# Optimization experiments

Measured on AMD Instinct MI355X. Metric: run time of the kernel, lower is better.

The kernel has to match this reference:

```python
import math
import jax, jax.numpy as jnp
from jax import lax
import numpy as np

D_MODEL = 1024
BATCH = 4
SEQ = 8192
DEPTH = 2

D_MIX = D_MODEL
HEAD_DIM = 64
M_WIDTH = D_MIX // 2
M_HEAD_DIM = 128
M_HEADS = M_WIDTH // M_HEAD_DIM
M_CHUNK = 64
CONV_W = 4
B_WIDTH = D_MIX // 4
B_HEADS = B_WIDTH // HEAD_DIM
MOBA_BLOCK = 256
MOBA_TOPK = 3
N_WIDTH = D_MIX // 4
N_HEADS = N_WIDTH // HEAD_DIM
CMP_LEN = 32
CMP_STRIDE = 16
CMP_HIDDEN = 128
SEL_BLOCK = 64
SEL_TOPK = 16
WINDOW = 512
Q_BLOCK = 64
D_FF = 4 * D_MODEL
ROPE_THETA = 500000.0
ROT_DIM = HEAD_DIM // 4
NORM_EPS = 1e-6
NEG = -1e30
BIG = 1e9

SPLITS = ((M_WIDTH,) * 4 + (M_HEADS, M_HEADS)
          + (B_WIDTH,) * 3
          + (N_WIDTH,) + (HEAD_DIM,) * 6
          + (3 * N_HEADS,))
D_IN = sum(SPLITS)
SPLIT_POINTS = tuple(int(v) for v in np.cumsum(SPLITS)[:-1])


def rmsnorm(x, g):
    xf = x.astype(jnp.float32)
    y = xf * lax.rsqrt(jnp.mean(xf * xf, axis=-1, keepdims=True) + NORM_EPS)
    return (y * g.astype(jnp.float32)).astype(x.dtype)


def partial_rope(x):
    S = x.shape[-2]
    half = ROT_DIM // 2
    inv_freq = jnp.exp(-math.log(ROPE_THETA) * jnp.arange(half, dtype=jnp.float32) * (2.0 / ROT_DIM))
    ang = jnp.arange(S, dtype=jnp.float32)[:, None] * inv_freq[None, :]
    cos, sin = jnp.cos(ang), jnp.sin(ang)
    x1, x2, rest = x[..., :half], x[..., half:ROT_DIM], x[..., ROT_DIM:]
    return jnp.concatenate([x1 * cos - x2 * sin, x2 * cos + x1 * sin, rest], axis=-1)


def causal_conv(x, w):
    S = x.shape[1]
    xp = jnp.pad(x, ((0, 0), (CONV_W - 1, 0), (0, 0)))
    return sum(xp[:, j:j + S] * w[j] for j in range(CONV_W))


def masked_softmax(s, mask):
    p = jax.nn.softmax(jnp.where(mask, s, NEG), axis=-1)
    return jnp.where(mask, p, 0.0)


def mlstm(q, k, v, o_pre, i_pre, f_pre, norm_g):
    B, S, _ = q.shape
    NC, L, H, D = S // M_CHUNK, M_CHUNK, M_HEADS, M_HEAD_DIM

    def to_chunks(t):
        return t.reshape(B, NC, L, H, D).transpose(1, 0, 3, 2, 4)

    qc, kc, vc = to_chunks(q), to_chunks(k) * (D ** -0.5), to_chunks(v)
    lf = jax.nn.log_sigmoid(f_pre).reshape(B, NC, L, H).transpose(1, 0, 3, 2)
    li = i_pre.reshape(B, NC, L, H).transpose(1, 0, 3, 2)
    causal = jnp.tril(jnp.ones((L, L), dtype=bool))

    def step(carry, xs):
        C, n, m = carry
        qt, kt, vt, lft, lit = xs
        b = jnp.cumsum(lft, axis=-1)
        dmat = jnp.where(causal, b[..., :, None] - b[..., None, :] + lit[..., None, :], -jnp.inf)
        inter = b + m[..., None]
        m_t = jnp.maximum(inter, jnp.max(dmat, axis=-1))
        w_intra = jnp.exp(dmat - m_t[..., None])
        w_prev = jnp.exp(inter - m_t)
        s = jnp.einsum('bhtd,bhsd->bhts', qt, kt) * w_intra
        num = jnp.einsum('bhts,bhse->bhte', s, vt) + w_prev[..., None] * jnp.einsum('bhtd,bhde->bhte', qt, C)
        den = jnp.sum(s, axis=-1) + w_prev * jnp.einsum('bhtd,bhd->bht', qt, n)
        h = num / jnp.maximum(jnp.abs(den), jnp.exp(-m_t))[..., None]
        b_last = b[..., -1]
        g = b_last[..., None] - b + lit
        m_new = jnp.maximum(b_last + m, jnp.max(g, axis=-1))
        a = jnp.exp(b_last + m - m_new)
        w_s = jnp.exp(g - m_new[..., None])
        C = a[..., None, None] * C + jnp.einsum('bhs,bhsd,bhse->bhde', w_s, kt, vt)
        n = a[..., None] * n + jnp.einsum('bhs,bhsd->bhd', w_s, kt)
        return (C, n, m_new), h

    init = (jnp.zeros((B, H, D, D), jnp.float32), jnp.zeros((B, H, D), jnp.float32),
            jnp.zeros((B, H), jnp.float32))
    _, h = lax.scan(step, init, (qc, kc, vc, lf, li))
    h = h.transpose(1, 0, 3, 2, 4).reshape(B, S, H, D)
    h = rmsnorm(h, norm_g.reshape(H, D)).reshape(B, S, M_WIDTH)
    return jax.nn.sigmoid(o_pre) * h


def moba(q, k, v, q_g, k_g):
    B, S, _ = q.shape
    H, D, BS = B_HEADS, HEAD_DIM, MOBA_BLOCK
    heads = lambda t: t.reshape(B, S, H, D).transpose(0, 2, 1, 3)
    q = partial_rope(rmsnorm(heads(q), q_g))
    k = partial_rope(rmsnorm(heads(k), k_g))
    v = heads(v)
    NB = -(-S // BS)
    pad = NB * BS - S
    kp = jnp.pad(k, ((0, 0), (0, 0), (0, pad), (0, 0)))
    vp = jnp.pad(v, ((0, 0), (0, 0), (0, pad), (0, 0)))
    kb = kp.reshape(B, H, NB, BS, D)
    vb = vp.reshape(B, H, NB, BS, D)
    kmean = jnp.mean(kb, axis=3)
    topk = min(MOBA_TOPK, NB)
    scale = D ** -0.5
    gather = jax.vmap(jax.vmap(lambda blocks, idx: blocks[idx]))

    def block(j):
        t0 = j * Q_BLOCK
        tq = t0 + jnp.arange(Q_BLOCK)
        qj = lax.dynamic_slice_in_dim(q, t0, Q_BLOCK, axis=2)
        own = t0 // BS
        gs = jnp.einsum('bhqd,bhnd->bhqn', qj, kmean)
        gs = jnp.where(jnp.arange(NB) < own, gs, NEG)
        _, idx = lax.top_k(gs, topk)
        gk, gv = gather(kb, idx), gather(vb, idx)
        s_sel = jnp.einsum('bhqd,bhqrkd->bhqrk', qj, gk) * scale
        s_sel = jnp.where((jnp.arange(topk) < own)[:, None], s_sel, NEG).reshape(B, H, Q_BLOCK, topk * BS)
        ko = lax.dynamic_slice_in_dim(kp, own * BS, BS, axis=2)
        vo = lax.dynamic_slice_in_dim(vp, own * BS, BS, axis=2)
        s_own = jnp.einsum('bhqd,bhkd->bhqk', qj, ko) * scale
        s_own = jnp.where(own * BS + jnp.arange(BS)[None, :] <= tq[:, None], s_own, NEG)
        p = jax.nn.softmax(jnp.concatenate([s_sel, s_own], axis=-1), axis=-1)
        p_sel = p[..., :topk * BS].reshape(B, H, Q_BLOCK, topk, BS)
        p_own = p[..., topk * BS:]
        return (jnp.einsum('bhqrk,bhqrkd->bhqd', p_sel, gv)
                + jnp.einsum('bhqk,bhkd->bhqd', p_own, vo))

    out = lax.map(block, jnp.arange(S // Q_BLOCK))
    return out.transpose(1, 0, 3, 2, 4).reshape(B, S, B_WIDTH)


def nsa(q, kc, vc, ks, vs, kw, vw, g_pre, q_g, k_g, pe, w1, w2):
    B, S, _ = q.shape
    H, D = N_HEADS, HEAD_DIM
    scale = D ** -0.5
    q = rmsnorm(q.reshape(B, S, H, D), q_g).transpose(0, 2, 1, 3)
    qr = partial_rope(q)
    ks = partial_rope(rmsnorm(ks, k_g[1]))
    kw = partial_rope(rmsnorm(kw, k_g[2]))

    n_sub = CMP_LEN // CMP_STRIDE
    Nc = S // CMP_STRIDE - n_sub + 1

    def compress(t, pe_, w1_, w2_):
        c = t.reshape(B, S // CMP_STRIDE, CMP_STRIDE, D)
        blocks = jnp.concatenate([c[:, r:Nc + r] for r in range(n_sub)], axis=2) + pe_
        hid = jax.nn.silu(blocks.reshape(B, Nc, CMP_LEN * D) @ w1_)
        return hid @ w2_

    Kc = rmsnorm(compress(kc, pe[0], w1[0], w2[0]), k_g[0])
    Vc = compress(vc, pe[1], w1[1], w2[1])
    c_end = jnp.arange(Nc) * CMP_STRIDE + CMP_LEN - 1

    Nsel = S // SEL_BLOCK
    c_start = np.arange(Nc) * CMP_STRIDE
    s_start = np.arange(Nsel) * SEL_BLOCK
    overlap = jnp.asarray(((c_start[:, None] < s_start[None, :] + SEL_BLOCK)
                           & (c_start[:, None] + CMP_LEN > s_start[None, :])).astype(np.float32))
    ksb = ks.reshape(B, Nsel, SEL_BLOCK, D)
    vsb = vs.reshape(B, Nsel, SEL_BLOCK, D)
    ksel = min(SEL_TOPK, Nsel)
    gather_b = jax.vmap(lambda blocks, idx: blocks[idx])
    kw_pad = jnp.pad(kw, ((0, 0), (WINDOW, 0), (0, 0)))
    vw_pad = jnp.pad(vw, ((0, 0), (WINDOW, 0), (0, 0)))
    gates = jax.nn.sigmoid(g_pre).reshape(B, S, 3, H)

    def block(j):
        t0 = j * Q_BLOCK
        tq = t0 + jnp.arange(Q_BLOCK)
        qj = lax.dynamic_slice_in_dim(q, t0, Q_BLOCK, axis=2)
        qrj = lax.dynamic_slice_in_dim(qr, t0, Q_BLOCK, axis=2)
        s_c = jnp.einsum('bhqd,bcd->bhqc', qj, Kc) * scale
        p_c = masked_softmax(s_c, c_end[None, :] <= tq[:, None])
        o_c = jnp.einsum('bhqc,bcd->bhqd', p_c, Vc)
        imp = jnp.einsum('bhqc,cn->bqn', p_c, overlap)
        blk_q = tq // SEL_BLOCK
        jn = jnp.arange(Nsel)
        causal_blk = jn[None, :] <= blk_q[:, None]
        forced = causal_blk & ((jn[None, :] == 0) | (jn[None, :] >= blk_q[:, None] - 1))
        imp = jnp.where(forced, BIG, jnp.where(causal_blk, imp, NEG))
        _, sidx = lax.top_k(imp, ksel)
        gk, gv = gather_b(ksb, sidx), gather_b(vsb, sidx)
        pos = sidx[..., None] * SEL_BLOCK + jnp.arange(SEL_BLOCK)
        mask_s = (pos <= tq[None, :, None, None])[:, None]
        s_s = jnp.where(mask_s, jnp.einsum('bhqd,bqrkd->bhqrk', qrj, gk) * scale, NEG)
        p_s = jax.nn.softmax(s_s.reshape(B, H, Q_BLOCK, ksel * SEL_BLOCK), axis=-1)
        o_s = jnp.einsum('bhqrk,bqrkd->bhqd', p_s.reshape(B, H, Q_BLOCK, ksel, SEL_BLOCK), gv)
        kwj = lax.dynamic_slice_in_dim(kw_pad, t0, WINDOW + Q_BLOCK, axis=1)
        vwj = lax.dynamic_slice_in_dim(vw_pad, t0, WINDOW + Q_BLOCK, axis=1)
        posw = t0 - WINDOW + jnp.arange(WINDOW + Q_BLOCK)
        mask_w = ((posw[None, :] <= tq[:, None]) & (posw[None, :] > tq[:, None] - WINDOW)
                  & (posw[None, :] >= 0))
        s_w = jnp.where(mask_w, jnp.einsum('bhqd,bkd->bhqk', qrj, kwj) * scale, NEG)
        o_w = jnp.einsum('bhqk,bkd->bhqd', jax.nn.softmax(s_w, axis=-1), vwj)
        gj = lax.dynamic_slice_in_dim(gates, t0, Q_BLOCK, axis=1).transpose(0, 2, 3, 1)[..., None]
        return gj[:, 0] * o_c + gj[:, 1] * o_s + gj[:, 2] * o_w

    out = lax.map(block, jnp.arange(S // Q_BLOCK))
    return out.transpose(1, 0, 3, 2, 4).reshape(B, S, N_WIDTH)


def setup_inputs(seed: int = 0) -> dict:
    key = jax.random.key(seed)
    ks = jax.random.split(key, 20)
    nrm = lambda k, shape, s: jax.random.normal(k, shape, jnp.float32) * s
    L = DEPTH
    b_i = nrm(ks[2], (L, M_HEADS), 0.1)
    b_f = jnp.linspace(3.0, 6.0, M_HEADS, dtype=jnp.float32)[None, :] + nrm(ks[3], (L, M_HEADS), 0.1)
    return {
        "x": nrm(ks[0], (BATCH, SEQ, D_MODEL), 1.0),
        "w_in": nrm(ks[1], (L, D_MODEL, D_IN), D_MODEL ** -0.5),
        "b_if": jnp.concatenate([b_i, b_f], axis=-1),
        "conv_qk": nrm(ks[4], (L, CONV_W, 2 * M_WIDTH), CONV_W ** -0.5),
        "m_norm": 1.0 + nrm(ks[5], (L, M_WIDTH), 0.02),
        "moba_qk_norm": 1.0 + nrm(ks[6], (L, 2, HEAD_DIM), 0.02),
        "nsa_q_norm": 1.0 + nrm(ks[7], (L, HEAD_DIM), 0.02),
        "nsa_k_norm": 1.0 + nrm(ks[8], (L, 3, HEAD_DIM), 0.02),
# ... rest of the reference not shown
```

## Files before the change

kernel.hip:

```cpp
#include <hip/hip_runtime.h>
#include <hip/hip_cooperative_groups.h>
#include <cstdio>
#include <cstdint>
namespace cg = cooperative_groups;
namespace pg8 {
#define PG8_LAS __attribute__((address_space(3)))
typedef unsigned short bf16_t;
typedef short bf16x8 __attribute__((ext_vector_type(8)));
typedef float f32x4 __attribute__((ext_vector_type(4)));
typedef unsigned u32x4 __attribute__((ext_vector_type(4)));
constexpr int BM = 256, BK = 64, HALF = 128, HTB = HALF * BK * 2  , STAGE_BYTES = 8 * HTB, NXCD = 8, WGM = 8;

__host__ __device__ __forceinline__ int lds_byte(int r, int c) { const int st = (r >> 4) * 2 + (c >> 5), rr = r & 15, cc = c & 31, ob = rr * 64 + cc * 2; return st * 1024 + (ob ^ (((ob >> 9) & 1) << 5)); }
__host__ __device__ __forceinline__ void stage_rc(int b, int& R, int& C) { const int st = b / 1024, sb = b % 1024, swz = sb ^ (((sb >> 9) & 1) << 5); R = (st >> 1) * 16 + swz / 64; C = (st & 1) * 32 + (swz % 64) / 2; }
__host__ __device__ __forceinline__ int perm32(int rho) { const int n = rho >> 4, i = rho & 15; return 8 * (i >> 2) + 4 * n + (i & 3); }

struct Unit { int pm, pn; };
struct Gemm { const bf16_t* A; const bf16_t* Bt; int M, N, K; };

struct StaticOrder {
    int nM, nN, nwg, G, c;
    __host__ __device__ void init(int M, int N, int G_, int c_) { nM = M / BM; nN = N / BM; nwg = nM * nN; G = G_; c = c_; }
    __host__ __device__ bool next(int i, Unit& u) const {
        const long L = (long)i * G + c; if (L >= nwg) return false;
// ... 192 lines not shown
    }
    PG8_WAIT_V(0);
    if constexpr (!ALIGN_EPI) { if (wr == 0) PG8_BAR; }
    PG8_BAR;
    if constexpr (Epi::AFTER_DRAIN) { E.fused(acc, cur, wr, wc, fr, fq, lds, wid, lane); S.done(cur); }
#undef PG8_SA
#undef PG8_SB
#undef PG8_STAGE
#undef PG8_LDA
#undef PG8_LDB
#undef PG8_MMA
#undef PG8_WAIT_V
#undef PG8_WAIT_L
#undef PG8_BAR
#undef PG8_SCHED
}
}

typedef unsigned short bf16;
constexpr int NB = 4, SEQ = 8192, T = NB * SEQ, DM = 1024, DFF = 4096, DEPTH = 2;
constexpr int DIN = 3476, DINP = 3584;
constexpr int C_MQ = 0, C_MK = 512, C_MV = 1024, C_MO = 1536, C_BQ = 2048, C_BK = 2304, C_BV = 2560, C_NQ = 2816,
              C_NKC = 3072, C_NVC = 3136, C_NKS = 3200, C_NVS = 3264, C_NKW = 3328, C_NVW = 3392, C_GATE = 3456;
constexpr int NCMP = 511;
constexpr float EPS = 1e-6f;

__device__ __forceinline__ float bf2f(bf16 v) { return __builtin_bit_cast(float, (unsigned)v << 16); }
__device__ __forceinline__ bf16 f2bf(float f) { return (bf16)pg8::f2bf_u(f); }
template <int MASK> __device__ __forceinline__ float shx(float v) {
    if constexpr (MASK == 32) { auto rr = __builtin_amdgcn_permlane32_swap(__float_as_uint(v), __float_as_uint(v), false, false);
        return __uint_as_float(__builtin_amdgcn_mbcnt_lo(~0u, 0u) == 32u ? rr[0] : rr[1]); }
    else return __uint_as_float((unsigned)__builtin_amdgcn_ds_swizzle((int)__float_as_uint(v), 0x1F | (MASK << 10)));
}
template <int MASK> __device__ __forceinline__ unsigned shxu(unsigned v) { return __float_as_uint(shx<MASK>(__uint_as_float(v))); }
__device__ __forceinline__ float wave_sum(float v) {
    v += shx<1>(v); v += shx<2>(v); v += shx<4>(v); v += shx<8>(v); v += shx<16>(v);
    auto rr = __builtin_amdgcn_permlane32_swap(__float_as_uint(v), __float_as_uint(v), false, false); return __uint_as_float(rr[0]) + __uint_as_float(rr[1]);
}
__device__ __forceinline__ float wave_max(float v) {
    v = fmaxf(v, shx<1>(v)); v = fmaxf(v, shx<2>(v)); v = fmaxf(v, shx<4>(v)); v = fmaxf(v, shx<8>(v)); v = fmaxf(v, shx<16>(v));
    auto rr = __builtin_amdgcn_permlane32_swap(__float_as_uint(v), __float_as_uint(v), false, false); return fmaxf(__uint_as_float(rr[0]), __uint_as_float(rr[1]));
}
__device__ __forceinline__ float zf_() { float z = 0.f; asm volatile("" : "+v"(z)); return z; }
__device__ __forceinline__ float rcpf_(float x) { return __builtin_amdgcn_rcpf(x); }
__device__ __forceinline__ float sigmoidf_(float x) { return rcpf_(1.f + __expf(-x)); }
__device__ __forceinline__ float log_sigmoidf_(float x) { return fminf(x, 0.f) - __logf(1.f + __expf(-fabsf(x))); }
__device__ __forceinline__ void rope_cs(int pos, int f, float& c, float& s) {
    const float invf = f == 0 ? 1.0f : f == 1 ? 0.193922758102417f : f == 2 ? 0.03760603442788124f : f == 3 ? 0.007292666472494602f : f == 4 ? 0.0014142136787995696f
                     : f == 5 ? 0.00027424818836152554f : f == 6 ? 5.318298644851893e-05f : 1.031338433676865e-05f;
    const float ang = (float)pos * invf;
    const float k = rintf(ang * 0.15915493667125702f);
    float r = fmaf(-k, 6.2831854820251465f, ang); r = fmaf(-k, -1.7484555314695172e-07f, r);
    c = __cosf(r); s = __sinf(r);
}


__device__ __forceinline__ float dot64(const bf16* __restrict__ kp, const float* q) {
    const uint4* k4 = (const uint4*)kp; float a = 0.f;
#pragma unroll
    for (int j = 0; j < 8; ++j) { const uint4 w = k4[j]; const unsigned ww[4] = {w.x, w.y, w.z, w.w};
#pragma unroll
        for (int e = 0; e < 4; ++e) { a = fmaf(q[8 * j + 2 * e], __builtin_bit_cast(float, ww[e] << 16), a); a = fmaf(q[8 * j + 2 * e + 1], __builtin_bit_cast(float, ww[e] & 0xffff0000u), a); } }
    return a;
}
__device__ __forceinline__ void dot64x4(const bf16* __restrict__ kp, const float (*q)[64], float (&a)[4]) {
    const uint4* k4 = (const uint4*)kp; a[0] = a[1] = a[2] = a[3] = 0.f;
#pragma unroll
    for (int j = 0; j < 8; ++j) { const uint4 w = k4[j]; const unsigned ww[4] = {w.x, w.y, w.z, w.w};
#pragma unroll
        for (int e = 0; e < 4; ++e) { const float k0 = __builtin_bit_cast(float, ww[e] << 16), k1 = __builtin_bit_cast(float, ww[e] & 0xffff0000u);
#pragma unroll
            for (int h = 0; h < 4; ++h) { a[h] = fmaf(q[h][8 * j + 2 * e], k0, a[h]); a[h] = fmaf(q[h][8 * j + 2 * e + 1], k1, a[h]); } } }
}

__host__ __device__ __forceinline__ int win_src(int n) {
    if (n < 2048) return n;
    if (n < 3456) return n + 8;
    if (n < 3464) return n - 3456 + 2048;
    if (n < 3476) return n;
    return -1;
}


__device__ __forceinline__ void ph_convert_w(const float* __restrict__ W, int K, int N, int NP, bf16* __restrict__ WT, int mode, int item, bool act, int t, float* tile  , const float* __restrict__ gk = nullptr) {
    const int nbx = NP / 64; const int n0 = (item % nbx) * 64, k0 = (item / nbx) * 64, c = t & 63, r = t >> 6;
    if (act) { const int src = mode ? win_src(n0 + c) : (n0 + c);
#pragma unroll
        for (int i = 0; i < 16; ++i) { const int k = r + 4 * i; tile[k * 65 + c] = (src >= 0) ? W[(size_t)(k0 + k) * N + src] * (gk ? gk[k0 + k] : 1.f) : 0.f; } }
    __syncthreads();
    if (act) {
#pragma unroll 4
        for (int i = 0; i < 16; ++i) { const int n = r + 4 * i; WT[(size_t)(n0 + n) * K + k0 + c] = f2bf(tile[c * 65 + n]); } }
    __syncthreads();
}
__device__ __forceinline__ void ph_rmsnorm_row(const float* __restrict__ x, const float* __restrict__ g, bf16* __restrict__ H, int row, int lane) {
    const float4* xr = (const float4*)(x + (size_t)row * DM) + lane;
    float4 v[4]; float s = 0.f;
#pragma unroll
    for (int j = 0; j < 4; ++j) { v[j] = xr[64 * j]; s += v[j].x * v[j].x + v[j].y * v[j].y + v[j].z * v[j].z + v[j].w * v[j].w; }
    const float rstd = rsqrtf(wave_sum(s) * (1.f / DM) + EPS);
    uint2* o = (uint2*)(H + (size_t)row * DM) + lane;
#pragma unroll
    for (int j = 0; j < 4; ++j) { const float4 gg = ((const float4*)g)[lane + 64 * j];
        uint2 w; w.x = pg8::pk2bf(v[j].x * rstd * gg.x, v[j].y * rstd * gg.y); w.y = pg8::pk2bf(v[j].z * rstd * gg.z, v[j].w * rstd * gg.w); o[64 * j] = w; }
}
typedef unsigned u32x4p __attribute__((ext_vector_type(4)));
__device__ __forceinline__ void ph_x_row(const float* __restrict__ x, bf16* __restrict__ XB, unsigned long long* __restrict__ ssq, int row, int lane) {
    const float4* xr = (const float4*)(x + (size_t)row * DM) + lane;
    float4 v[4]; float s = 0.f;
#pragma unroll
    for (int j = 0; j < 4; ++j) { v[j] = xr[64 * j]; s += v[j].x * v[j].x + v[j].y * v[j].y + v[j].z * v[j].z + v[j].w * v[j].w; }
    s = wave_sum(s);
    uint2* o = (uint2*)(XB + (size_t)row * DM) + lane;
#pragma unroll
    for (int j = 0; j < 4; ++j) { uint2 w; w.x = pg8::cvtpk_bf16(v[j].x, v[j].y); w.y = pg8::cvtpk_bf16(v[j].z, v[j].w); o[64 * j] = w; }
    if (lane == 0) ssq[row] = (unsigned long long)(s * 1048576.0f + 0.5f);
}
__device__ __forceinline__ void ph_prep(bf16* __restrict__ P, const float* __restrict__ tab, const float* __restrict__ moba_g, const float* __restrict__ nsa_qg, const float* __restrict__ nsa_kg,
                                        float* __restrict__ kmean, int item, bool act, int t, float* red  ) {
    const int lane = t & 63, wid = t >> 6, tb = item % 128, kind = item / 128, rg = lane >> 3, dch = lane & 7;
    if (act) {
        int col; const float* g; bool rope;
        if (kind < 4) { col = C_BQ + kind * 64; g = moba_g; rope = true; }
        else if (kind < 8) { col = C_BK + (kind - 4) * 64; g = moba_g + 64; rope = true; }
        else if (kind < 12) { col = C_NQ + (kind - 8) * 64; g = nsa_qg; rope = false; }
        else if (kind == 12) { col = C_NKS; g = nsa_kg + 64; rope = true; }
        else { col = C_NKW; g = nsa_kg + 128; rope = true; }
        float gd[8];
#pragma unroll
        for (int e = 0; e < 8; ++e) gd[e] = g[dch * 8 + e];
        const int row0 = tb * 256 + wid * 64 + rg;
        u32x4p raw[8];
#pragma unroll
        for (int it = 0; it < 8; ++it) raw[it] = *(const u32x4p*)(P + (size_t)(row0 + it * 8) * DINP + col + dch * 8);
        float ks[8];
#pragma unroll
        for (int e = 0; e < 8; ++e) ks[e] = 0.f;
#pragma unroll
        for (int it = 0; it < 8; ++it) {
// ... 912 lines not shown
    }
}
__device__ __forceinline__ void mlstm_scan(bf16* __restrict__ CT, float* __restrict__ nst, const float* __restrict__ dec, int item, int tid) {
    asm volatile("" : "+v"(tid));
    const int bh = item / 9, part = item % 9;
    if (part < 8) {
        bf16* base = CT + (size_t)bh * 128 * 16384 + (part * 512 + tid) * 4;
        float C[4] = {0.f, 0.f, 0.f, 0.f};
        for (int c0 = 0; c0 < 128; c0 += 16) {
            uint2 w[16];
#pragma unroll
            for (int k = 0; k < 16; ++k) w[k] = *(const uint2*)(base + (size_t)(c0 + k) * 16384);
#pragma unroll
            for (int k = 0; k < 16; ++k) { const float a = dec[bh * 128 + c0 + k];
                uint2 o; o.x = cvtpk(C[0], C[1]); o.y = cvtpk(C[2], C[3]); *(uint2*)(base + (size_t)(c0 + k) * 16384) = o;
                C[0] = fmaf(a, C[0], __builtin_bit_cast(float, w[k].x << 16)); C[1] = fmaf(a, C[1], __builtin_bit_cast(float, w[k].x & 0xffff0000u));
                C[2] = fmaf(a, C[2], __builtin_bit_cast(float, w[k].y << 16)); C[3] = fmaf(a, C[3], __builtin_bit_cast(float, w[k].y & 0xffff0000u)); }
        }
    } else if (tid < 128) {
        float* base = nst + (size_t)bh * 128 * 128 + tid; float C = 0.f;
        for (int c = 0; c < 128; ++c) { const float dC = base[(size_t)c * 128]; base[(size_t)c * 128] = C; C = dec[bh * 128 + c] * C + dC; }
    }
}

__device__ __forceinline__ void mlstm_m3_phase(const bf16* __restrict__ P, const bf16* __restrict__ QK2, const float* __restrict__ G, const float* __restrict__ bif,
                                               const bf16* __restrict__ CT, const float* __restrict__ nst, const float* __restrict__ mnorm, bf16* __restrict__ MIX, int bid, int Gd, int tid, LAS unsigned char* lds) {
    asm volatile("" : "+v"(tid));
    const int lane = tid & 63, wid = __builtin_amdgcn_readfirstlane(tid >> 6), hi = lane >> 5, r32 = lane & 31;
    LAS float* gs = (LAS float*)(lds + ML_G_OFF);
    MlRaw raw;
    if (bid < 2048) ml_load<true>(raw, P, QK2, G, bif, bid, tid);
    for (int u = bid; u < 2048; u += Gd) {
    const int c = u & 127, h = (u >> 7) & 3, b = u >> 9, t0 = c * 64;
    if (tid >= 128 && tid < 256) gs[256 + tid - 128] = nst[(size_t)u * 128 + tid - 128];
    mlstm_gates(raw, tid, gs);
    {
        const int s = tid >> 3;
#pragma unroll
        for (int pass = 0; pass < 2; ++pass) { const int ch = (tid & 7) + 8 * pass;
            *(LAS u32x4v*)(lds + ML_Q_OFF + s * MQ_PITCH + ch * 16) = raw.q[pass];
            *(LAS u32x4v*)(lds + ML_K_OFF + s * MQ_PITCH + ch * 16) = raw.k[pass];
            *(LAS u32x4v*)(lds + ML_V_OFF + s * MV_PITCH + ch * 16) = raw.v[pass]; }
    }
    if (u + Gd < 2048) ml_load<true>(raw, P, QK2, G, bif, u + Gd, tid);
    __syncthreads();
    const int tb = wid & 1, eb = wid >> 1, t = 32 * tb + r32;
    bf16x8 qf[8];
#pragma unroll
    for (int ks = 0; ks < 8; ++ks) qf[ks] = *(LAS const bf16x8*)(lds + ML_Q_OFF + t * MQ_PITCH + ks * 32 + hi * 16);
    f32x16 ni;
#pragma unroll
    for (int r = 0; r < 16; ++r) ni[r] = zf_();
    { const bf16* ctp = CT + (size_t)u * 16384 + (size_t)(32 * eb + r32) * 128 + hi * 8;
      bf16x8 cf[8];
#pragma unroll
      for (int ks = 0; ks < 8; ++ks) cf[ks] = *(const bf16x8*)(ctp + ks * 16);
#pragma unroll
      for (int ks = 0; ks < 8; ++ks) ni = __builtin_amdgcn_mfma_f32_32x32x16_bf16(cf[ks], qf[ks], ni, 0, 0, 0); }
    f32x16 p0, p1;
#pragma unroll
    for (int r = 0; r < 16; ++r) { p0[r] = zf_(); p1[r] = p0[r]; }
    { LAS const unsigned char* ka = lds + ML_K_OFF + r32 * MQ_PITCH + hi * 16;
#pragma unroll
      for (int ks = 0; ks < 8; ++ks) { const bf16x8 a0 = *(LAS const bf16x8*)(ka + ks * 32); p0 = __builtin_amdgcn_mfma_f32_32x32x16_bf16(a0, qf[ks], p0, 0, 0, 0); }
      if (tb == 1) {
#pragma unroll
          for (int ks = 0; ks < 8; ++ks) { const bf16x8 a1 = *(LAS const bf16x8*)(ka + 32 * MQ_PITCH + ks * 32); p1 = __builtin_amdgcn_mfma_f32_32x32x16_bf16(a1, qf[ks], p1, 0, 0, 0); } } }
    const float bt = gs[64 + t], Ft = __expf(bt);
    float dsum = 0.f;
#pragma unroll
    for (int r = 0; r < 16; ++r) { const int s0 = crow(r, hi);
        { const float w = (s0 <= t) ? __expf(bt - gs[64 + s0] + gs[128 + s0]) : 0.f; p0[r] *= w; dsum += p0[r]; }
        { const int s1 = s0 + 32; const float w = (s1 <= t) ? __expf(bt - gs[64 + s1] + gs[128 + s1]) : 0.f; p1[r] *= w; dsum += p1[r]; } }
    float qn = 0.f;
#pragma unroll
    for (int ks = 0; ks < 8; ++ks)
#pragma unroll
        for (int j = 0; j < 8; ++j) qn = fmaf(bf2f((bf16)qf[ks][j]), gs[256 + ks * 16 + hi * 8 + j], qn);
    dsum += shx<32>(dsum); qn += shx<32>(qn);
    const float den = dsum + Ft * qn, inv = rcpf_(fmaxf(fabsf(den), 1.f));
    f32x16 na;
#pragma unroll
    for (int r = 0; r < 16; ++r) na[r] = zf_();
    { const int g = lane >> 4, i = lane & 15;
      LAS const unsigned char* trb = lds + ML_V_OFF + (4 * hi + (i >> 2)) * MV_PITCH + (16 * (g & 1) + 4 * (i & 3)) * 2 + eb * 64;
#pragma unroll
      for (int ss = 0; ss < 4; ++ss) { if (ss >= 2 && tb == 0) break;
          unsigned w[4];
#pragma unroll
          for (int e = 0; e < 4; ++e) { const int r = 8 * (ss & 1) + 2 * e; w[e] = (ss < 2) ? cvtpk(p0[r], p0[r + 1]) : cvtpk(p1[r], p1[r + 1]); }
          const u32x4v wv = {w[0], w[1], w[2], w[3]}; const bf16x8 pf = __builtin_bit_cast(bf16x8, wv);
          const s16x4 lo = lds_tr(trb + ss * 16 * MV_PITCH), hi4 = lds_tr(trb + ss * 16 * MV_PITCH + 8 * MV_PITCH);
          const bf16x8 vt = {lo[0], lo[1], lo[2], lo[3], hi4[0], hi4[1], hi4[2], hi4[3]};
          na = __builtin_amdgcn_mfma_f32_32x32x16_bf16(vt, pf, na, 0, 0, 0); } }
    float ssq = 0.f;
#pragma unroll
    for (int r = 0; r < 16; ++r) { na[r] = (na[r] + Ft * ni[r]) * inv; ssq += na[r] * na[r]; }
    ssq += shx<32>(ssq);
    if (hi == 0) gs[384 + eb * 64 + t] = ssq;
    __syncthreads();
    const float rstd = rsqrtf((gs[384 + t] + gs[384 + 64 + t] + gs[384 + 128 + t] + gs[384 + 192 + t]) * (1.f / 128.f) + EPS);
    const size_t row = (size_t)b * SEQ + t0 + t;
#pragma unroll
    for (int gq = 0; gq < 4; ++gq) { const int cc = h * 128 + 32 * eb + 8 * gq + 4 * hi;
        const uint2 ow = *(const uint2*)(P + row * DINP + C_MO + cc); const float4 mn = *(const float4*)(mnorm + cc);
        const float o0 = sigmoidf_(__builtin_bit_cast(float, ow.x << 16)), o1 = sigmoidf_(__builtin_bit_cast(float, ow.x & 0xffff0000u)), o2 = sigmoidf_(__builtin_bit_cast(float, ow.y << 16)), o3 = sigmoidf_(__builtin_bit_cast(float, ow.y & 0xffff0000u));
        uint2 w; w.x = cvtpk(na[4 * gq] * rstd * mn.x * o0, na[4 * gq + 1] * rstd * mn.y * o1); w.y = cvtpk(na[4 * gq + 2] * rstd * mn.z * o2, na[4 * gq + 3] * rstd * mn.w * o3);
        *(uint2*)(MIX + row * DM + cc) = w; }
    __syncthreads();
    }
}


typedef float f32x4v __attribute__((ext_vector_type(4)));
__device__ __forceinline__ void compress_item(const bf16* __restrict__ P, const bf16* __restrict__ w1t  , const float* __restrict__ c1  , const float* __restrict__ w2  ,
                                              const float* __restrict__ kg0, bf16* __restrict__ KVcb, int item, int tid, LAS unsigned char* lds) {
    asm volatile("" : "+v"(tid));
    const int lane = tid & 63, wid = __builtin_amdgcn_readfirstlane(tid >> 6), hi = lane >> 5, r32 = lane & 31;
    const int kv = item >> 5, b = (item >> 3) & 3, i0 = (item & 7) * 64;
    const int rb = wid & 1, cb = wid >> 1;
    const int irow = min(i0 + 32 * rb + r32, NCMP - 1);
    const bf16* xa = P + ((size_t)b * SEQ + 16 * irow) * DINP + (kv ? C_NVC : C_NKC) + hi * 8;
    const bf16* wb = w1t + ((size_t)kv * 128 + 32 * cb + r32) * 2048 + hi * 8;
    f32x16 acc;
#pragma unroll
    for (int r = 0; r < 16; ++r) acc[r] = zf_();
    for (int p0 = 0; p0 < 32; p0 += 4) {
        bf16x8 af[16], bfr[16];
#pragma unroll
        for (int q = 0; q < 16; ++q) { const int p = p0 + (q >> 2), dq = q & 3;
            af[q] = *(const bf16x8*)(xa + (size_t)p * DINP + dq * 16); bfr[q] = *(const bf16x8*)(wb + p * 64 + dq * 16); }
#pragma unroll
        for (int q = 0; q < 16; ++q) acc = __builtin_amdgcn_mfma_f32_32x32x16_bf16(af[q], bfr[q], acc, 0, 0, 0);
    }
    LAS float* hid = (LAS float*)lds;
    { LAS f32x4v* w2s = (LAS f32x4v*)(lds + 64 * 132 * 4); const f32x4v* w2g = (const f32x4v*)(w2 + (size_t)kv * 128 * 64);
#pragma unroll
      for (int q = 0; q < 4; ++q) w2s[tid + 512 * q] = w2g[tid + 512 * q]; }
    { const float cj = c1[kv * 128 + 32 * cb + r32];
#pragma unroll
      for (int r = 0; r < 16; ++r) { const float a = acc[r] + cj; hid[(32 * rb + crow(r, hi)) * 132 + 32 * cb + r32] = a * rcpf_(1.f + __expf(-a)); } }
    __syncthreads();
    {
        const int il = tid >> 3, d0 = (tid & 7) * 8;
        float o[8];
#pragma unroll
        for (int e = 0; e < 8; ++e) o[e] = 0.f;
        LAS const float* wp = (LAS const float*)(lds + 64 * 132 * 4) + d0;
#pragma unroll 8
        for (int j = 0; j < 128; ++j) { const float hv = hid[il * 132 + j]; const f32x4v wa = *(LAS const f32x4v*)(wp + j * 64), wb4 = *(LAS const f32x4v*)(wp + j * 64 + 4);
            o[0] = fmaf(hv, wa[0], o[0]); o[1] = fmaf(hv, wa[1], o[1]); o[2] = fmaf(hv, wa[2], o[2]); o[3] = fmaf(hv, wa[3], o[3]);
            o[4] = fmaf(hv, wb4[0], o[4]); o[5] = fmaf(hv, wb4[1], o[5]); o[6] = fmaf(hv, wb4[2], o[6]); o[7] = fmaf(hv, wb4[3], o[7]); }
        if (kv == 0) { float ss = 0.f;
#pragma unroll
            for (int e = 0; e < 8; ++e) ss += o[e] * o[e];
            ss += shx<1>(ss); ss += shx<2>(ss); ss += shx<4>(ss);
            const float rstd = rsqrtf(ss * (1.f / 64.f) + EPS);
#pragma unroll
            for (int e = 0; e < 8; ++e) o[e] *= rstd * kg0[d0 + e]; }
        const int i = i0 + il;
        if (i >= NCMP) {
#pragma unroll
            for (int e = 0; e < 8; ++e) o[e] = 0.f; }
        u32x4v w; w[0] = cvtpk(o[0], o[1]); w[1] = cvtpk(o[2], o[3]); w[2] = cvtpk(o[4], o[5]); w[3] = cvtpk(o[6], o[7]);
        *(u32x4v*)(KVcb + (((size_t)kv * NB + b) * 512 + i) * 64 + d0) = w;
    }
    __syncthreads();
}
__device__ __forceinline__ void cmp_c1_item(const float* __restrict__ pe, const float* __restrict__ w1, float* __restrict__ c1, int item, int tid, LAS unsigned char* lds) {
    const int lk = item >> 4, j0 = (item & 15) * 8, jj = tid & 7, kk = tid >> 3;
    const float* pp = pe + (size_t)lk * 2048; const float* ww = w1 + (size_t)lk * 2048 * 128 + j0 + jj;
    float a = 0.f;
#pragma unroll 8
    for (int k = kk; k < 2048; k += 64) a = fmaf(pp[k], ww[(size_t)k * 128], a);
    LAS float* red = (LAS float*)lds;
    red[tid] = a;
    __syncthreads();
    if (tid < 8) { float s = 0.f; for (int q = 0; q < 64; ++q) s += red[q * 8 + tid]; c1[lk * 128 + j0 + tid] = s; }
    __syncthreads();
}

#define XB_TMO      128
#define XB_XCNT(j)  (256  + 64 * (j))
#define XB_XSUB(j)  (1280 + 64 * (j))
#define XB_XGEN(j)  (2304 + 64 * (j))
#define XB_TOP      3328
#define XB_TOPGEN   3392
#define XCD_BAR_WORDS 3456
#define XB_SPIN_CAP (1u << 22)

__device__ __forceinline__ unsigned xb_ld(unsigned* p)              { return __hip_atomic_load(p, __ATOMIC_RELAXED, __HIP_MEMORY_SCOPE_AGENT); }
__device__ __forceinline__ unsigned xb_add(unsigned* p, unsigned v) { return __hip_atomic_fetch_add(p, v, __ATOMIC_RELAXED, __HIP_MEMORY_SCOPE_AGENT); }
__device__ __forceinline__ unsigned xb_xcc_id() { return (unsigned)__builtin_amdgcn_s_getreg((3 << 11) | 20) & 0xFu; }
#define XB_SPIN(cond, bar) do { unsigned _sp = 0; while (cond) { __builtin_amdgcn_s_sleep(1); \
    if ((++_sp & 255u) == 0u) { if (xb_ld(&(bar)[XB_TMO])) break; if (_sp > XB_SPIN_CAP) { atomicAdd(&(bar)[XB_TMO], 1u); break; } } } } while (0)

struct XcdBarrier {
    unsigned* bar; unsigned x;
// ... 112 lines not shown
#define IN(k) KARG(const float*, 8 * (k))
        unsigned char* ws = KARG(unsigned char*, 8 * 17); float* out = KARG(float*, 8 * 16);
        bf16* Wb = (bf16*)(ws + WS_W); bf16* HM = (bf16*)(ws + WS_HM); float* Gt = (float*)(ws + WS_G); float* tab = (float*)(ws + WS_TAB); float* kmean = (float*)(ws + WS_KMEAN);
        float* KVc = (float*)(ws + WS_KVC); float* nst = (float*)(ws + WS_NST); float* dec = (float*)(ws + WS_DEC); bf16* KVcb = (bf16*)(ws + WS_KVCB); bf16* W1t = (bf16*)(ws + WS_W1T); float* C1 = (float*)(ws + WS_C1); bf16* P = (bf16*)(ws + WS_P); bf16* CT = (bf16*)(ws + WS_C); bf16* QK2 = (bf16*)(ws + WS_C + 64 * MiB); bf16* XB = QK2  ; unsigned long long* SSA = (unsigned long long*)(ws + WS_SSP); unsigned long long* SSB = SSA + T;     bf16* U = (bf16*)(ws + WS_U);
        const int l = ph == 0 ? 0 : (ph - 1) / 8, j = ph == 0 ? -1 : (ph - 1) % 8;
        const float* x = IN(0);
        const float* xin = l == 0 ? x : out;
        const bf16* WinT = Wb + l * W_LAYER; const bf16* WoT = WinT + (size_t)DINP * DM; const bf16* W1T = WoT + (size_t)DM * DM; const bf16* W2T = W1T + (size_t)DFF * DM;
        if (ph == 0) {
            PH_LOCALS
            const float* w_in = IN(1); const float* w_out = IN(11); const float* w_ff1 = IN(14); const float* w_ff2 = IN(15);
            for (int rep = 0; rep < DUP_PRO; ++rep) {
            for (int ll = 0; ll < DEPTH; ++ll) {
                bf16* WinT_ = Wb + ll * W_LAYER; bf16* WoT_ = WinT_ + (size_t)DINP * DM; bf16* W1T_ = WoT_ + (size_t)DM * DM; bf16* W2T_ = W1T_ + (size_t)DFF * DM;
                for (int mt = 0; mt < 4; ++mt) {
                    const float* W; int K, N, NP, mode; bf16* WT;
                    const float* gk = nullptr;
                    if (mt == 0) { W = w_in + (size_t)ll * DM * DIN; K = DM; N = DIN; NP = DINP; WT = WinT_; mode = 1; gk = IN(12) + ll * DM; }
                    else if (mt == 1) { W = w_out + (size_t)ll * DM * DM; K = DM; N = DM; NP = DM; WT = WoT_; mode = 0; }
                    else if (mt == 2) { W = w_ff1 + (size_t)ll * DM * DFF; K = DM; N = DFF; NP = DFF; WT = W1T_; mode = 0; gk = IN(13) + ll * DM; }
                    else { W = w_ff2 + (size_t)ll * DFF * DM; K = DFF; N = DM; NP = DM; WT = W2T_; mode = 0; }
                    const int nit = (NP / 64) * (K / 64);
                    for (int it0 = 0; it0 < nit; it0 += NVB) { const int it = it0 + vb; ph_convert_w(W, K, N, NP, WT, mode, it, it < nit, t256, (float*)smh, gk); }
                }
            }
            for (int lk = 0; lk < DEPTH * 2; ++lk) {
                const int nit = 2 * 32;
                for (int it0 = 0; it0 < nit; it0 += NVB) { const int it = it0 + vb; ph_convert_w(IN(9) + (size_t)lk * 2048 * 128, 2048, 128, 128, W1t + (size_t)lk * 128 * 2048, 0, it, it < nit, t256, (float*)smh); }
            }
            for (int it = bid; it < 64; it += G) cmp_c1_item(IN(8), IN(9), C1, it, tid, (LAS unsigned char*)lds);
            for (int i = bid * 512 + tid; i < SEQ * 8; i += G * 512) { const int pos = i >> 3, f = i & 7;
                float c_, s_; rope_cs(pos, f, c_, s_);
                tab[pos * 16 + f] = c_; tab[pos * 16 + 8 + f] = s_; }
            for (int row = gwv; row < T; row += NGW) ph_x_row(x, XB, SSA, row, lane);
            }
        } else if (j == 0 || j >= 5) {
            pg8::Gemm g; pg8::EpiAny E; int N; const bool last = (l + 1 == DEPTH);
            if (j == 0) { g = pg8::Gemm{XB, WinT, T, DINP, DM}; N = DINP; E = pg8::EpiAny{0, true, P, DINP, Gt, C_GATE, nullptr, nullptr, nullptr, SSA}; }
            else if (j == 5) { g = pg8::Gemm{HM, WoT, T, DM, DM}; N = DM; E = pg8::EpiAny{2, false, nullptr, DM, nullptr, 0, xin, out, XB, SSB}; }
            else if (j == 6) { g = pg8::Gemm{XB, W1T, T, DFF, DM}; N = DFF; E = pg8::EpiAny{1, true, U, DFF, nullptr, 0, nullptr, nullptr, nullptr, SSB}; }
            else { g = pg8::Gemm{U, W2T, T, DM, DFF}; N = DM; E = pg8::EpiAny{2, false, nullptr, DM, nullptr, 0, out, out, last ? nullptr : XB, SSA}; }
            pg8::StaticOrder S; S.init(T, N, G, bid);
            for (int rep = 0; rep < ((j == 0 || j == 6) ? DUP_GEMM : 1); ++rep) pg8::gemm_phase<pg8::EpiAny, pg8::StaticOrder, true, true>((PG8_LAS unsigned char*)lds, g, S, E, tid);
        } else if (j == 1) {
            PH_LOCALS
            for (int rep = 0; rep < DUP_CMP; ++rep) for (int it = bid; it < 64; it += G) compress_item(P, W1t + (size_t)l * 2 * 128 * 2048, C1 + l * 256, IN(10) + (size_t)l * 2 * 128 * 64, IN(7) + l * 192, KVcb, it, tid, (LAS unsigned char*)lds);
            for (int it0 = 0; it0 < 128 * 14; it0 += NVB) { const int it = it0 + vb; ph_prep(P, tab, IN(5) + l * 128, IN(6) + l * 64, IN(7) + l * 192, kmean, it, it < 128 * 14, t256, (float*)smh); }
            for (int rep = 0; rep < DUP_QK2; ++rep) qk2_rows(P, IN(3) + (size_t)l * 4 * 1024, QK2, bid, G, tid);
            { unsigned long long z64 = 0ull; asm volatile("" : "+v"(z64)); for (int i = bid * 512 + tid; i < 2 * T; i += G * 512) SSA[i] = z64; }
        } else if (j == 2) {
            for (int rep = 0; rep < DUP_M1; ++rep) mlstm_m1_phase(P, QK2, Gt, IN(2) + l * 8, CT, nst, dec, bid, G, tid, (LAS unsigned char*)lds);
            for (int rep = 0; rep < DUP_MOBA; ++rep) for (int pu = bid; pu < 256; pu += G) { const int bh = pu >> 4, s = pu & 15;
                moba_unit(P, kmean, IN(5) + l * 128 + 64, HM, bh >> 2, bh & 3, 31 - s, tid, (LAS unsigned char*)lds); moba_unit(P, kmean, IN(5) + l * 128 + 64, HM, bh >> 2, bh & 3, s, tid, (LAS unsigned char*)lds); }
        } else if (j == 3) {
            for (int it = bid; it < 16 * 9; it += G) mlstm_scan(CT, nst, dec, it, tid);
            for (int rep = 0; rep < DUP_NSA; ++rep) for (int pu = bid; pu < 256; pu += G) { const int b_ = pu >> 6, s = pu & 63;
                nsa_unit(P, Gt, tab, KVcb, IN(7) + l * 192, HM, b_, 127 - s, tid, (LAS unsigned char*)lds); nsa_unit(P, Gt, tab, KVcb, IN(7) + l * 192, HM, b_, s, tid, (LAS unsigned char*)lds); }
        } else {
            for (int rep = 0; rep < DUP_M3; ++rep) mlstm_m3_phase(P, QK2, Gt, IN(2) + l * 8, CT, nst, IN(4) + l * 512, HM, bid, G, tid, (LAS unsigned char*)lds);
        }
        if (ph + 1 < NPH) { if (ph == 0) grid.sync(); else { XcdBarrier xbar; xbar.bar = (unsigned*)(ws + WS_BAR); xbar.x = xb_xcc_id(); xbar.st = xst; xcd_barrier(xbar); } }
    }
#undef IN
#undef KARG
#undef PH_LOCALS
}

extern "C" void kernel_launch(void* const* d_in, const int* in_sizes, int n_in, void* d_out, int out_size, void* d_ws, size_t ws_size, hipStream_t stream) {
    static int grid = 0;
    if (grid == 0) {
        if (n_in != 16 || in_sizes[0] != T * DM || out_size != T * DM || ws_size < WS_END) { fprintf(stderr, "kernel_launch: unexpected shapes / workspace %zu < %zu\n", ws_size, (size_t)WS_END); grid = -1; return; }
        int dev = 0, cus = 0, per_cu = 0;
        if (hipGetDevice(&dev) != hipSuccess || hipDeviceGetAttribute(&cus, hipDeviceAttributeMultiprocessorCount, dev) != hipSuccess) { grid = -1; return; }
        if (hipFuncSetAttribute((const void*)hybrid_fwd, hipFuncAttributeMaxDynamicSharedMemorySize, LDS_BYTES) != hipSuccess) { fprintf(stderr, "kernel_launch: hipFuncSetAttribute failed\n"); grid = -1; return; }
        if (hipOccupancyMaxActiveBlocksPerMultiprocessor(&per_cu, (const void*)hybrid_fwd, 512, LDS_BYTES) != hipSuccess || per_cu < 1) { fprintf(stderr, "kernel_launch: occupancy query failed (%d)\n", per_cu); grid = -1; return; }
        grid = cus * per_cu;
        fprintf(stderr, "kernel_launch: grid %d (%d CUs x %d)\n", grid, cus, per_cu);
    }
    if (grid < 0) return;
// ... 9 lines not shown
```

Measured before the change: 3.554 ms.

## Split compress K-dim across waves, prefetch mLSTM loads, vectorize weight transpose

The NSA compression item now splits its 2048-long reduction across two wave groups and handles 32 rows per item, doubling the item count to 128 for more parallelism. Bias and SiLU are applied in the second stage after summing the two partial results held in LDS. The mLSTM m3 phase issues its global loads for CT and the output-gate pre-activations before the gate and sync work so their latency can overlap it. The weight conversion stores 16-byte vectors instead of scalar bf16 writes, and the x-row prep loop is unrolled by two; unused shuffle and helper functions are also added.

```diff
diff --git a/kernel.hip b/kernel.hip
--- a/kernel.hip
+++ b/kernel.hip
@@ -248,6 +248,9 @@
         return __uint_as_float(__builtin_amdgcn_mbcnt_lo(~0u, 0u) == 32u ? rr[0] : rr[1]); }
     else return __uint_as_float((unsigned)__builtin_amdgcn_ds_swizzle((int)__float_as_uint(v), 0x1F | (MASK << 10)));
 }
+__device__ __forceinline__ float xchg32(float v, int hi) { auto rr = __builtin_amdgcn_permlane32_swap(__float_as_uint(v), __float_as_uint(v), false, false); return __uint_as_float(hi ? rr[0] : rr[1]); }
+__device__ __forceinline__ float hsum32(float v) { auto rr = __builtin_amdgcn_permlane32_swap(__float_as_uint(v), __float_as_uint(v), false, false); return __uint_as_float(rr[0]) + __uint_as_float(rr[1]); }
+__device__ __forceinline__ float hmax32(float v) { auto rr = __builtin_amdgcn_permlane32_swap(__float_as_uint(v), __float_as_uint(v), false, false); return fmaxf(__uint_as_float(rr[0]), __uint_as_float(rr[1])); }
 template <int MASK> __device__ __forceinline__ unsigned shxu(unsigned v) { return __float_as_uint(shx<MASK>(__uint_as_float(v))); }
 __device__ __forceinline__ float wave_sum(float v) {
     v += shx<1>(v); v += shx<2>(v); v += shx<4>(v); v += shx<8>(v); v += shx<16>(v);
@@ -257,6 +260,9 @@
     v = fmaxf(v, shx<1>(v)); v = fmaxf(v, shx<2>(v)); v = fmaxf(v, shx<4>(v)); v = fmaxf(v, shx<8>(v)); v = fmaxf(v, shx<16>(v));
     auto rr = __builtin_amdgcn_permlane32_swap(__float_as_uint(v), __float_as_uint(v), false, false); return fmaxf(__uint_as_float(rr[0]), __uint_as_float(rr[1]));
 }
+__device__ __forceinline__ float sgprf(float c) { asm volatile("" : "+s"(c)); return c; }
+#define nbg (sgprf(-1e30f))
+__device__ __forceinline__ int mk_tid(int wave_s) { int t; asm volatile("v_mbcnt_lo_u32_b32 %0, -1, 0\n\tv_mbcnt_hi_u32_b32 %0, -1, %0" : "=v"(t)); return t + wave_s * 64; }
 __device__ __forceinline__ float zf_() { float z = 0.f; asm volatile("" : "+v"(z)); return z; }
 __device__ __forceinline__ float rcpf_(float x) { return __builtin_amdgcn_rcpf(x); }
 __device__ __forceinline__ float sigmoidf_(float x) { return rcpf_(1.f + __expf(-x)); }
@@ -298,15 +304,18 @@
 }
 
 
+typedef unsigned u32x4p __attribute__((ext_vector_type(4)));
 __device__ __forceinline__ void ph_convert_w(const float* __restrict__ W, int K, int N, int NP, bf16* __restrict__ WT, int mode, int item, bool act, int t, float* tile  , const float* __restrict__ gk = nullptr) {
     const int nbx = NP / 64; const int n0 = (item % nbx) * 64, k0 = (item / nbx) * 64, c = t & 63, r = t >> 6;
     if (act) { const int src = mode ? win_src(n0 + c) : (n0 + c);
 #pragma unroll
         for (int i = 0; i < 16; ++i) { const int k = r + 4 * i; tile[k * 65 + c] = (src >= 0) ? W[(size_t)(k0 + k) * N + src] * (gk ? gk[k0 + k] : 1.f) : 0.f; } }
     __syncthreads();
-    if (act) {
-#pragma unroll 4
-        for (int i = 0; i < 16; ++i) { const int n = r + 4 * i; WT[(size_t)(n0 + n) * K + k0 + c] = f2bf(tile[c * 65 + n]); } }
+    if (act) { const int n = t >> 2, kc = (t & 3) * 16;
+        u32x4p w0, w1;
+#pragma unroll
+        for (int e = 0; e < 4; ++e) { w0[e] = pg8::cvtpk_bf16(tile[(kc + 2 * e) * 65 + n], tile[(kc + 2 * e + 1) * 65 + n]); w1[e] = pg8::cvtpk_bf16(tile[(kc + 8 + 2 * e) * 65 + n], tile[(kc + 8 + 2 * e + 1) * 65 + n]); }
+        u32x4p* dst = (u32x4p*)(WT + (size_t)(n0 + n) * K + k0 + kc); dst[0] = w0; dst[1] = w1; }
     __syncthreads();
 }
 __device__ __forceinline__ void ph_rmsnorm_row(const float* __restrict__ x, const float* __restrict__ g, bf16* __restrict__ H, int row, int lane) {
@@ -320,7 +329,6 @@
     for (int j = 0; j < 4; ++j) { const float4 gg = ((const float4*)g)[lane + 64 * j];
         uint2 w; w.x = pg8::pk2bf(v[j].x * rstd * gg.x, v[j].y * rstd * gg.y); w.y = pg8::pk2bf(v[j].z * rstd * gg.z, v[j].w * rstd * gg.w); o[64 * j] = w; }
 }
-typedef unsigned u32x4p __attribute__((ext_vector_type(4)));
 __device__ __forceinline__ void ph_x_row(const float* __restrict__ x, bf16* __restrict__ XB, unsigned long long* __restrict__ ssq, int row, int lane) {
     const float4* xr = (const float4*)(x + (size_t)row * DM) + lane;
     float4 v[4]; float s = 0.f;
@@ -1299,7 +1307,16 @@
     if (bid < 2048) ml_load<true>(raw, P, QK2, G, bif, bid, tid);
     for (int u = bid; u < 2048; u += Gd) {
     const int c = u & 127, h = (u >> 7) & 3, b = u >> 9, t0 = c * 64;
-    if (tid >= 128 && tid < 256) gs[256 + tid - 128] = nst[(size_t)u * 128 + tid - 128];
+    const int tb = wid & 1, eb = wid >> 1, t = 32 * tb + r32;
+    bf16x8 cf[8]; uint2 opre[4]; float npv = 0.f;
+    { const bf16* ctp = CT + (size_t)u * 16384 + (size_t)(32 * eb + r32) * 128 + hi * 8;
+#pragma unroll
+      for (int ks = 0; ks < 8; ++ks) cf[ks] = *(const bf16x8*)(ctp + ks * 16);
+      const size_t row_ = (size_t)b * SEQ + t0 + t;
+#pragma unroll
+      for (int gq = 0; gq < 4; ++gq) opre[gq] = *(const uint2*)(P + row_ * DINP + C_MO + h * 128 + 32 * eb + 8 * gq + 4 * hi);
+      if (tid >= 128 && tid < 256) npv = nst[(size_t)u * 128 + tid - 128]; }
+    if (tid >= 128 && tid < 256) gs[256 + tid - 128] = npv;
     mlstm_gates(raw, tid, gs);
     {
         const int s = tid >> 3;
@@ -1311,19 +1328,14 @@
     }
     if (u + Gd < 2048) ml_load<true>(raw, P, QK2, G, bif, u + Gd, tid);
     __syncthreads();
-    const int tb = wid & 1, eb = wid >> 1, t = 32 * tb + r32;
     bf16x8 qf[8];
 #pragma unroll
     for (int ks = 0; ks < 8; ++ks) qf[ks] = *(LAS const bf16x8*)(lds + ML_Q_OFF + t * MQ_PITCH + ks * 32 + hi * 16);
     f32x16 ni;
 #pragma unroll
     for (int r = 0; r < 16; ++r) ni[r] = zf_();
-    { const bf16* ctp = CT + (size_t)u * 16384 + (size_t)(32 * eb + r32) * 128 + hi * 8;
-      bf16x8 cf[8];
-#pragma unroll
-      for (int ks = 0; ks < 8; ++ks) cf[ks] = *(const bf16x8*)(ctp + ks * 16);
-#pragma unroll
-      for (int ks = 0; ks < 8; ++ks) ni = __builtin_amdgcn_mfma_f32_32x32x16_bf16(cf[ks], qf[ks], ni, 0, 0, 0); }
+#pragma unroll
+    for (int ks = 0; ks < 8; ++ks) ni = __builtin_amdgcn_mfma_f32_32x32x16_bf16(cf[ks], qf[ks], ni, 0, 0, 0);
     f32x16 p0, p1;
 #pragma unroll
     for (int r = 0; r < 16; ++r) { p0[r] = zf_(); p1[r] = p0[r]; }
@@ -1370,7 +1382,7 @@
     const size_t row = (size_t)b * SEQ + t0 + t;
 #pragma unroll
     for (int gq = 0; gq < 4; ++gq) { const int cc = h * 128 + 32 * eb + 8 * gq + 4 * hi;
-        const uint2 ow = *(const uint2*)(P + row * DINP + C_MO + cc); const float4 mn = *(const float4*)(mnorm + cc);
+        const uint2 ow = opre[gq]; const float4 mn = *(const float4*)(mnorm + cc);
         const float o0 = sigmoidf_(__builtin_bit_cast(float, ow.x << 16)), o1 = sigmoidf_(__builtin_bit_cast(float, ow.x & 0xffff0000u)), o2 = sigmoidf_(__builtin_bit_cast(float, ow.y << 16)), o3 = sigmoidf_(__builtin_bit_cast(float, ow.y & 0xffff0000u));
         uint2 w; w.x = cvtpk(na[4 * gq] * rstd * mn.x * o0, na[4 * gq + 1] * rstd * mn.y * o1); w.y = cvtpk(na[4 * gq + 2] * rstd * mn.z * o2, na[4 * gq + 3] * rstd * mn.w * o3);
         *(uint2*)(MIX + row * DM + cc) = w; }
@@ -1384,15 +1396,15 @@
                                               const float* __restrict__ kg0, bf16* __restrict__ KVcb, int item, int tid, LAS unsigned char* lds) {
     asm volatile("" : "+v"(tid));
     const int lane = tid & 63, wid = __builtin_amdgcn_readfirstlane(tid >> 6), hi = lane >> 5, r32 = lane & 31;
-    const int kv = item >> 5, b = (item >> 3) & 3, i0 = (item & 7) * 64;
-    const int rb = wid & 1, cb = wid >> 1;
-    const int irow = min(i0 + 32 * rb + r32, NCMP - 1);
-    const bf16* xa = P + ((size_t)b * SEQ + 16 * irow) * DINP + (kv ? C_NVC : C_NKC) + hi * 8;
-    const bf16* wb = w1t + ((size_t)kv * 128 + 32 * cb + r32) * 2048 + hi * 8;
+    const int kv = item >> 6, b = (item >> 4) & 3, i0 = (item & 15) * 32;
+    const int cb = wid & 3, kh = wid >> 2;
+    const int irow = min(i0 + r32, NCMP - 1);
+    const bf16* xa = P + ((size_t)b * SEQ + 16 * irow + 16 * kh) * DINP + (kv ? C_NVC : C_NKC) + hi * 8;
+    const bf16* wb = w1t + ((size_t)kv * 128 + 32 * cb + r32) * 2048 + kh * 1024 + hi * 8;
     f32x16 acc;
 #pragma unroll
     for (int r = 0; r < 16; ++r) acc[r] = zf_();
-    for (int p0 = 0; p0 < 32; p0 += 4) {
+    for (int p0 = 0; p0 < 16; p0 += 4) {
         bf16x8 af[16], bfr[16];
 #pragma unroll
         for (int q = 0; q < 16; ++q) { const int p = p0 + (q >> 2), dq = q & 3;
@@ -1400,37 +1412,31 @@
 #pragma unroll
         for (int q = 0; q < 16; ++q) acc = __builtin_amdgcn_mfma_f32_32x32x16_bf16(af[q], bfr[q], acc, 0, 0, 0);
     }
-    LAS float* hid = (LAS float*)lds;
-    { LAS f32x4v* w2s = (LAS f32x4v*)(lds + 64 * 132 * 4); const f32x4v* w2g = (const f32x4v*)(w2 + (size_t)kv * 128 * 64);
+    LAS float* hid = (LAS float*)lds + kh * 32 * 132;
+    { LAS f32x4v* w2s = (LAS f32x4v*)(lds + 2 * 32 * 132 * 4); const f32x4v* w2g = (const f32x4v*)(w2 + (size_t)kv * 128 * 64);
 #pragma unroll
       for (int q = 0; q < 4; ++q) w2s[tid + 512 * q] = w2g[tid + 512 * q]; }
-    { const float cj = c1[kv * 128 + 32 * cb + r32];
-#pragma unroll
-      for (int r = 0; r < 16; ++r) { const float a = acc[r] + cj; hid[(32 * rb + crow(r, hi)) * 132 + 32 * cb + r32] = a * rcpf_(1.f + __expf(-a)); } }
+#pragma unroll
+    for (int r = 0; r < 16; ++r) hid[crow(r, hi) * 132 + 32 * cb + r32] = acc[r];
     __syncthreads();
     {
-        const int il = tid >> 3, d0 = (tid & 7) * 8;
-        float o[8];
-#pragma unroll
-        for (int e = 0; e < 8; ++e) o[e] = 0.f;
-        LAS const float* wp = (LAS const float*)(lds + 64 * 132 * 4) + d0;
+        const int il = tid >> 4, d0 = (tid & 15) * 4;
+        float o[4] = {0.f, 0.f, 0.f, 0.f};
+        LAS const float* ha = (LAS const float*)lds + il * 132; LAS const float* hb = ha + 32 * 132;
+        LAS const float* wp = (LAS const float*)(lds + 2 * 32 * 132 * 4) + d0;
+        const float* cj = c1 + kv * 128;
 #pragma unroll 8
-        for (int j = 0; j < 128; ++j) { const float hv = hid[il * 132 + j]; const f32x4v wa = *(LAS const f32x4v*)(wp + j * 64), wb4 = *(LAS const f32x4v*)(wp + j * 64 + 4);
-            o[0] = fmaf(hv, wa[0], o[0]); o[1] = fmaf(hv, wa[1], o[1]); o[2] = fmaf(hv, wa[2], o[2]); o[3] = fmaf(hv, wa[3], o[3]);
-            o[4] = fmaf(hv, wb4[0], o[4]); o[5] = fmaf(hv, wb4[1], o[5]); o[6] = fmaf(hv, wb4[2], o[6]); o[7] = fmaf(hv, wb4[3], o[7]); }
-        if (kv == 0) { float ss = 0.f;
-#pragma unroll
-            for (int e = 0; e < 8; ++e) ss += o[e] * o[e];
-            ss += shx<1>(ss); ss += shx<2>(ss); ss += shx<4>(ss);
+        for (int j = 0; j < 128; ++j) { const float a = ha[j] + hb[j] + cj[j]; const float hv = a * rcpf_(1.f + __expf(-a)); const f32x4v wa = *(LAS const f32x4v*)(wp + j * 64);
+            o[0] = fmaf(hv, wa[0], o[0]); o[1] = fmaf(hv, wa[1], o[1]); o[2] = fmaf(hv, wa[2], o[2]); o[3] = fmaf(hv, wa[3], o[3]); }
+        if (kv == 0) { float ss = o[0] * o[0] + o[1] * o[1] + o[2] * o[2] + o[3] * o[3];
+            ss += shx<1>(ss); ss += shx<2>(ss); ss += shx<4>(ss); ss += shx<8>(ss);
             const float rstd = rsqrtf(ss * (1.f / 64.f) + EPS);
 #pragma unroll
-            for (int e = 0; e < 8; ++e) o[e] *= rstd * kg0[d0 + e]; }
+            for (int e = 0; e < 4; ++e) o[e] *= rstd * kg0[d0 + e]; }
         const int i = i0 + il;
-        if (i >= NCMP) {
-#pragma unroll
-            for (int e = 0; e < 8; ++e) o[e] = 0.f; }
-        u32x4v w; w[0] = cvtpk(o[0], o[1]); w[1] = cvtpk(o[2], o[3]); w[2] = cvtpk(o[4], o[5]); w[3] = cvtpk(o[6], o[7]);
-        *(u32x4v*)(KVcb + (((size_t)kv * NB + b) * 512 + i) * 64 + d0) = w;
+        if (i >= NCMP) { o[0] = o[1] = o[2] = o[3] = 0.f; }
+        uint2 w; w.x = cvtpk(o[0], o[1]); w.y = cvtpk(o[2], o[3]);
+        *(uint2*)(KVcb + (((size_t)kv * NB + b) * 512 + i) * 64 + d0) = w;
     }
     __syncthreads();
 }
@@ -1609,7 +1615,7 @@
             for (int i = bid * 512 + tid; i < SEQ * 8; i += G * 512) { const int pos = i >> 3, f = i & 7;
                 float c_, s_; rope_cs(pos, f, c_, s_);
                 tab[pos * 16 + f] = c_; tab[pos * 16 + 8 + f] = s_; }
-            for (int row = gwv; row < T; row += NGW) ph_x_row(x, XB, SSA, row, lane);
+            for (int row = gwv; row < T; row += 2 * NGW) { ph_x_row(x, XB, SSA, row, lane); if (row + NGW < T) ph_x_row(x, XB, SSA, row + NGW, lane); }
             }
         } else if (j == 0 || j >= 5) {
             pg8::Gemm g; pg8::EpiAny E; int N; const bool last = (l + 1 == DEPTH);
@@ -1621,7 +1627,7 @@
             for (int rep = 0; rep < ((j == 0 || j == 6) ? DUP_GEMM : 1); ++rep) pg8::gemm_phase<pg8::EpiAny, pg8::StaticOrder, true, true>((PG8_LAS unsigned char*)lds, g, S, E, tid);
         } else if (j == 1) {
             PH_LOCALS
-            for (int rep = 0; rep < DUP_CMP; ++rep) for (int it = bid; it < 64; it += G) compress_item(P, W1t + (size_t)l * 2 * 128 * 2048, C1 + l * 256, IN(10) + (size_t)l * 2 * 128 * 64, IN(7) + l * 192, KVcb, it, tid, (LAS unsigned char*)lds);
+            for (int rep = 0; rep < DUP_CMP; ++rep) for (int it = bid; it < 128; it += G) compress_item(P, W1t + (size_t)l * 2 * 128 * 2048, C1 + l * 256, IN(10) + (size_t)l * 2 * 128 * 64, IN(7) + l * 192, KVcb, it, tid, (LAS unsigned char*)lds);
             for (int it0 = 0; it0 < 128 * 14; it0 += NVB) { const int it = it0 + vb; ph_prep(P, tab, IN(5) + l * 128, IN(6) + l * 64, IN(7) + l * 192, kmean, it, it < 128 * 14, t256, (float*)smh); }
             for (int rep = 0; rep < DUP_QK2; ++rep) qk2_rows(P, IN(3) + (size_t)l * 4 * 1024, QK2, bid, G, tid);
             { unsigned long long z64 = 0ull; asm volatile("" : "+v"(z64)); for (int i = bid * 512 + tid; i < 2 * T; i += G * 512) SSA[i] = z64; }
```

Result: no change. 3.488 ms (-1.9%).
